# Kernel optimization log

Hardware: AMD Instinct MI355X
Metric: run time of the kernel (lower is better)

The kernel has to match this reference:

```python
"""Two layers of a hybrid decoder trunk with Griffin-style gated parallel token mixers.

Each layer:
  h   = RMSNorm(x)
  z   = h @ W_in   (single combined projection; columns split among the HGRN2 head group,
                    the sliding-window attention head group and the two branch gates)
  y_A = HGRN2 gated linear recurrence with state expansion (chunkwise), per-head RMSNorm,
        swish output gate, projected to D_MODEL
  y_B = causal sliding-window (128) GQA with QK-norm, ALiBi and learned per-head sinks,
        banded blocks, projected to D_MODEL
  x   = x + W_o (sigmoid(g_A) * y_A + sigmoid(g_B) * y_B)
  x   = x + W_down relu(W_up RMSNorm(x))^2
Input x: (BATCH, SEQ, D_MODEL) float32.  Output: (BATCH, SEQ, D_MODEL).
"""
import jax, jax.numpy as jnp
from jax import lax
import numpy as np

D_MODEL = 2048
BATCH = 2
SEQ = 16384
DEPTH = 2

HG_HEADS = 8
HG_KDIM = 128
HG_VDIM = 128
HG_QF = HG_HEADS * HG_KDIM
HG_WIDTH = HG_HEADS * HG_VDIM
HG_CHUNK = 64
AT_HEADS = 16
AT_KV_HEADS = 2
AT_HEAD_DIM = 64
AT_GROUP = AT_HEADS // AT_KV_HEADS
AT_WIDTH = AT_HEADS * AT_HEAD_DIM
AT_KV_WIDTH = AT_KV_HEADS * AT_HEAD_DIM
WINDOW = 128
BLOCK = 128
D_FF = 4 * D_MODEL
EPS = 1e-6

SPLIT_SIZES = (HG_QF, HG_QF, HG_WIDTH, HG_WIDTH, AT_WIDTH, AT_KV_WIDTH, AT_KV_WIDTH, D_MODEL, D_MODEL)
D_IN = sum(SPLIT_SIZES)


def rmsnorm(x, g):
    xf = x.astype(jnp.float32)
    y = xf * lax.rsqrt(jnp.mean(xf * xf, axis=-1, keepdims=True) + EPS)
    return (y * g.astype(jnp.float32)).astype(x.dtype)


def alibi_slopes(n):
    return jnp.asarray(2.0 ** (-8.0 * (np.arange(n, dtype=np.float32) + 1.0) / n), dtype=jnp.float32)


def hgrn2(q, f_logit, i, lb):
    """q, f_logit: (B,T,H*K); i: (B,T,H*V); lb: (H*K,) lower bound. Returns (B,T,H,V) float32."""
    bsz, t_len, _ = q.shape
    n_chunks = t_len // HG_CHUNK
    c = HG_CHUNK
    lb = lb.astype(jnp.float32)
    qf = jax.nn.silu(q.astype(jnp.float32))
    fg = lb + (1.0 - lb) * jax.nn.sigmoid(f_logit.astype(jnp.float32))
    kf = 1.0 - fg
    logf = jnp.log(fg)

    def chunks(a, d):
        return a.reshape(bsz, n_chunks, c, HG_HEADS, d).transpose(0, 1, 3, 2, 4)

    q_c = chunks(qf, HG_KDIM)
    k_c = chunks(kf, HG_KDIM)
    g_c = chunks(logf, HG_KDIM)
    v_c = chunks(i.astype(jnp.float32), HG_VDIM)
    cum = jnp.cumsum(g_c, axis=3)
    ref = cum[:, :, :, c // 2 - 1:c // 2]
    a = jnp.einsum('bnhck,bnhsk->bnhcs', q_c * jnp.exp(cum - ref), k_c * jnp.exp(ref - cum))
    causal = jnp.tril(jnp.ones((c, c), dtype=bool))
    a = jnp.where(causal, a, 0.0)
    o_intra = jnp.einsum('bnhcs,bnhsv->bnhcv', a, v_c)
    last = cum[:, :, :, -1:]
    q_out = q_c * jnp.exp(cum)
    k_state = k_c * jnp.exp(last - cum)
    decay_last = jnp.exp(last[:, :, :, 0, :])

    def step(state, xs):
        qo, ks, vs, dl = xs
        o = jnp.einsum('bhck,bhkv->bhcv', qo, state)
        state = dl[..., None] * state + jnp.einsum('bhck,bhcv->bhkv', ks, vs)
        return state, o

    xs = (jnp.moveaxis(q_out, 1, 0), jnp.moveaxis(k_state, 1, 0),
          jnp.moveaxis(v_c, 1, 0), jnp.moveaxis(decay_last, 1, 0))
    s0 = jnp.zeros((bsz, HG_HEADS, HG_KDIM, HG_VDIM), jnp.float32)
    _, o_inter = lax.scan(step, s0, xs)
    o = o_intra + jnp.moveaxis(o_inter, 0, 1)
    return o.transpose(0, 1, 3, 2, 4).reshape(bsz, t_len, HG_HEADS, HG_VDIM)


def swa_sinks(q, k, v, sinks):
    """q: (B,T,Hq,D); k, v: (B,T,Hkv,D); sinks: (Hq,). Causal window WINDOW, banded blocks."""
    bsz, t_len = q.shape[0], q.shape[1]
    nb = t_len // BLOCK
    qb = q.reshape(bsz, nb, BLOCK, AT_KV_HEADS, AT_GROUP, AT_HEAD_DIM)
    pad = jnp.zeros((bsz, BLOCK, AT_KV_HEADS, AT_HEAD_DIM), k.dtype)

    def band(a):
        ap = jnp.concatenate([pad, a], axis=1).reshape(bsz, nb + 1, BLOCK, AT_KV_HEADS, AT_HEAD_DIM)
        return jnp.concatenate([ap[:, :-1], ap[:, 1:]], axis=2)

    kb = band(k)
    vb = band(v)
    scale = AT_HEAD_DIM ** -0.5
    s = jnp.einsum('bnqhgd,bnkhd->bnhgqk', qb, kb).astype(jnp.float32) * scale
    qi = jnp.arange(BLOCK)[:, None]
    kj = jnp.arange(2 * BLOCK)[None, :]
    dist = qi + BLOCK - kj
    in_band = (dist >= 0) & (dist < WINDOW)
    blk = jnp.arange(nb)[:, None, None]
    valid = in_band[None] & ((blk > 0) | (kj[None] >= BLOCK))
    slopes = alibi_slopes(AT_HEADS)
    bias = -slopes[:, None, None] * dist.astype(jnp.float32)[None]
    s = s + bias.reshape(AT_KV_HEADS, AT_GROUP, BLOCK, 2 * BLOCK)[None, None]
    s = jnp.where(valid[None, :, None, None], s, -jnp.inf)
    sink = sinks.astype(jnp.float32).reshape(AT_KV_HEADS, AT_GROUP)[None, None, :, :, None, None]
    m = jnp.maximum(jnp.max(s, axis=-1, keepdims=True), sink)
    p = jnp.exp(s - m)
    p = p / (jnp.sum(p, axis=-1, keepdims=True) + jnp.exp(sink - m))
    o = jnp.einsum('bnhgqk,bnkhd->bnqhgd', p.astype(v.dtype), vb)
    return o.reshape(bsz, t_len, AT_WIDTH)


def setup_inputs(seed: int = 0) -> dict:
    key = jax.random.key(seed)
    ks = jax.random.split(key, 14)
    f32 = jnp.float32
    L = DEPTH
    return {
        "x": jax.random.normal(ks[0], (BATCH, SEQ, D_MODEL), f32),
        "norm_mix": 1.0 + 0.1 * jax.random.normal(ks[1], (L, D_MODEL), f32),
        "w_in": jax.random.normal(ks[2], (L, D_MODEL, D_IN), f32) * D_MODEL ** -0.5,
        "lb_logits": 0.5 * jax.random.normal(ks[3], (L, HG_QF), f32),
        "hg_norm": 1.0 + 0.1 * jax.random.normal(ks[4], (L, HG_VDIM), f32),
        "q_norm": 1.0 + 0.1 * jax.random.normal(ks[5], (L, AT_HEAD_DIM), f32),
        "k_norm": 1.0 + 0.1 * jax.random.normal(ks[6], (L, AT_HEAD_DIM), f32),
        "sinks": 0.5 * jax.random.normal(ks[7], (L, AT_HEADS), f32),
        "w_hg_out": jax.random.normal(ks[8], (L, HG_WIDTH, D_MODEL), f32) * HG_WIDTH ** -0.5,
        "w_at_out": jax.random.normal(ks[9], (L, AT_WIDTH, D_MODEL), f32) * AT_WIDTH ** -0.5,
        "w_out": jax.random.normal(ks[10], (L, D_MODEL, D_MODEL), f32) * D_MODEL ** -0.5,
        "norm_ffn": 1.0 + 0.1 * jax.random.normal(ks[11], (L, D_MODEL), f32),
        "w_up": jax.random.normal(ks[12], (L, D_MODEL, D_FF), f32) * D_MODEL ** -0.5,
        "w_down": jax.random.normal(ks[13], (L, D_FF, D_MODEL), f32) * (0.5 * D_FF ** -0.5),
    }


def reference(x, norm_mix, w_in, lb_logits, hg_norm, q_norm, k_norm, sinks,
              w_hg_out, w_at_out, w_out, norm_ffn, w_up, w_down):
    bsz, t_len, _ = x.shape
    lbp = jax.nn.softmax(lb_logits.astype(jnp.float32), axis=0)
    lower_bounds = jnp.cumsum(lbp, axis=0) - lbp[0:1]
    offsets = [int(v) for v in np.cumsum(SPLIT_SIZES)[:-1]]
    for l in range(DEPTH):
        h = rmsnorm(x, norm_mix[l])
        z = h @ w_in[l]
        hq, hf, hi, hgate, aq, ak, av, g_hg, g_at = jnp.split(z, offsets, axis=-1)
        o_hg = hgrn2(hq, hf, hi, lower_bounds[l]).astype(x.dtype)
        o_hg = rmsnorm(o_hg, hg_norm[l]) * jax.nn.silu(hgate.reshape(bsz, t_len, HG_HEADS, HG_VDIM))
        y_hg = o_hg.reshape(bsz, t_len, HG_WIDTH) @ w_hg_out[l]
        qa = rmsnorm(aq.reshape(bsz, t_len, AT_HEADS, AT_HEAD_DIM), q_norm[l])
        ka = rmsnorm(ak.reshape(bsz, t_len, AT_KV_HEADS, AT_HEAD_DIM), k_norm[l])
        va = av.reshape(bsz, t_len, AT_KV_HEADS, AT_HEAD_DIM)
        y_at = swa_sinks(qa, ka, va, sinks[l]) @ w_at_out[l]
        mixed = jax.nn.sigmoid(g_hg) * y_hg + jax.nn.sigmoid(g_at) * y_at
        x = x + mixed @ w_out[l]
        h2 = rmsnorm(x, norm_ffn[l])
        x = x + jnp.square(jax.nn.relu(h2 @ w_up[l])) @ w_down[l]
    return x
```

## Files before the change

kernel.hip:

```cpp
#include <hip/hip_runtime.h>
#include <hip/hip_cooperative_groups.h>
#include <cstdio>
#include <cstdint>
namespace cg = cooperative_groups;
namespace pg8 {
#define PG8_LAS __attribute__((address_space(3)))
typedef unsigned short bf16_t;
typedef short bf16x8 __attribute__((ext_vector_type(8)));
typedef float f32x4 __attribute__((ext_vector_type(4)));
typedef unsigned u32x4 __attribute__((ext_vector_type(4)));
constexpr int BM = 256, BK = 64, HALF = 128, HTB = HALF * BK * 2  , STAGE_BYTES = 8 * HTB, NXCD = 8, WGM = 8;

__host__ __device__ __forceinline__ int lds_byte(int r, int c) { const int st = (r >> 4) * 2 + (c >> 5), rr = r & 15, cc = c & 31, ob = rr * 64 + cc * 2; return st * 1024 + (ob ^ (((ob >> 9) & 1) << 5)); }
__host__ __device__ __forceinline__ void stage_rc(int b, int& R, int& C) { const int st = b / 1024, sb = b % 1024, swz = sb ^ (((sb >> 9) & 1) << 5); R = (st >> 1) * 16 + swz / 64; C = (st & 1) * 32 + (swz % 64) / 2; }
__host__ __device__ __forceinline__ int perm32(int rho) { const int n = rho >> 4, i = rho & 15; return 8 * (i >> 2) + 4 * n + (i & 3); }

struct Unit { int pm, pn; };
struct Gemm { const bf16_t* A; const bf16_t* Bt; int M, N, K; };

struct StaticOrder {
    int nM, nN, nwg, G, c, rep;
    __host__ __device__ void init(int M, int N, int G_, int c_, int rep_ = 1) { nM = M / BM; nN = N / BM; nwg = nM * nN; G = G_; c = c_; rep = rep_; }
    __host__ __device__ bool next(int i, Unit& u) const {
        int L = i * G + c; if (L >= nwg * rep) return false; if (L >= nwg) L -= nwg;
        int wgid = (int)L; { const int q = nwg / NXCD, r = nwg % NXCD, xcd = wgid % NXCD, off = wgid / NXCD; wgid = (xcd < r ? xcd * (q + 1) : r * (q + 1) + (xcd - r) * q) + off; }
        const int nig = WGM * nN, gid = wgid / nig, fm = gid * WGM, gsz = (nM - fm) < WGM ? (nM - fm) : WGM;
        u.pm = fm + ((wgid % nig) % gsz); u.pn = (wgid % nig) / gsz; return true;
    }
    __device__ __forceinline__ void a_ready(const Unit&) const {}
    __device__ __forceinline__ void done(const Unit&) const {}
};
__device__ __forceinline__ unsigned cvt_pk_bf16(float lo, float hi) { unsigned r; asm volatile("v_cvt_pk_bf16_f32 %0, %1, %2" : "=v"(r) : "v"(lo), "v"(hi)); return r; }
typedef float f32x2 __attribute__((ext_vector_type(2)));
template <class Epi, class Sched, bool ALIGN_EPI = false, bool SP2 = false>
__device__ __forceinline__ void gemm_phase(PG8_LAS unsigned char* lds, const Gemm g, const Sched& S, const Epi& E, int tid_in) {
    int tid_ = tid_in; asm volatile("" : "+v"(tid_));
    const int tid = tid_, wid = __builtin_amdgcn_readfirstlane(tid >> 6), lane = tid & 63, wr = wid >> 2, wc = wid & 3, fr = lane & 15, fq = lane >> 4;
    const int K = g.K, nt = K / BK;
    unsigned voffA[2], voffB[2];
// ... 152 lines not shown

constexpr int LDS_BYTES = 147456;
#ifndef PH
#define PH 0xFFFF
#endif
#define ON(k) ((PH >> (k)) & 1)
#ifndef REP_G1
#define REP_G1 1
#endif
#ifndef REP_G5
#define REP_G5 1
#endif
#ifndef REP_G23
#define REP_G23 1
#endif
#ifndef REP_P0
#define REP_P0 1
#endif
#ifndef XSYNC
#define XSYNC 0
#endif
#ifndef REP_HA
#define REP_HA 1
#endif

namespace pg8 {
struct EpiIn {
    static constexpr bool PERM = true, AFTER_DRAIN = false;
    const float* rs; const float* lb; unsigned char* Z;
    __device__ __forceinline__ void operator()(const f32x4 (&acc)[2][2][4][2], const Unit& u, int wr, int wc, int fr, int fq) const {
// ... 54 lines not shown
        for (int ai = 0; ai < 2; ++ai)
#pragma unroll
            for (int m = 0; m < 4; ++m) { const size_t off = (size_t)(row0 + ai * HALF + m * 16) * 2048 + col0;
#pragma unroll
                for (int bj = 0; bj < 2; ++bj) { const u32x4 g = *(const u32x4*)(gate + off + bj * HALF);
                    f32x4 v0 = acc[ai][bj][m][0], v1 = acc[ai][bj][m][1];
                    v0[0] *= bflo(g.x); v0[1] *= bfhi(g.x); v0[2] *= bflo(g.y); v0[3] *= bfhi(g.y); v1[0] *= bflo(g.z); v1[1] *= bfhi(g.z); v1[2] *= bflo(g.w); v1[3] *= bfhi(g.w);
                    if (MODE == 1) { const u32x4 t = *(const u32x4*)(t1 + off + bj * HALF);
                        v0[0] += bflo(t.x); v0[1] += bfhi(t.x); v0[2] += bflo(t.y); v0[3] += bfhi(t.y); v1[0] += bflo(t.z); v1[1] += bfhi(t.z); v1[2] += bflo(t.w); v1[3] += bfhi(t.w); }
                    u32x4 w; w.x = cvt_pk_bf16(v0[0], v0[1]); w.y = cvt_pk_bf16(v0[2], v0[3]); w.z = cvt_pk_bf16(v1[0], v1[1]); w.w = cvt_pk_bf16(v1[2], v1[3]);
                    *(u32x4*)(dst + off + bj * HALF) = w; } }
    }
};
struct EpiRes {
    static constexpr bool PERM = true, AFTER_DRAIN = false;
    const float* resid; float* out; bf16_t* xb; float* part;
    __device__ __forceinline__ void operator()(const f32x4 (&acc)[2][2][4][2], const Unit& u, int wr, int wc, int fr, int fq) const {
        const int row0 = u.pm * BM + wr * 64 + fr, col0 = u.pn * BM + wc * 32 + 8 * fq;
#pragma unroll
        for (int ai = 0; ai < 2; ++ai)
#pragma unroll
            for (int m = 0; m < 4; ++m) { const int row = row0 + ai * HALF + m * 16; const size_t off = (size_t)row * 2048 + col0; float ss = 0.f;
#pragma unroll
                for (int bj = 0; bj < 2; ++bj) { const f32x4 r0 = *(const f32x4*)(resid + off + bj * HALF), r1 = *(const f32x4*)(resid + off + bj * HALF + 4);
                    const f32x4 o0 = r0 + acc[ai][bj][m][0], o1 = r1 + acc[ai][bj][m][1];
                    *(f32x4*)(out + off + bj * HALF) = o0; *(f32x4*)(out + off + bj * HALF + 4) = o1;
                    if (xb) { ss += (o0[0] * o0[0] + o0[1] * o0[1]) + (o0[2] * o0[2] + o0[3] * o0[3]) + (o1[0] * o1[0] + o1[1] * o1[1]) + (o1[2] * o1[2] + o1[3] * o1[3]);
                        u32x4 w; w.x = cvt_pk_bf16(o0[0], o0[1]); w.y = cvt_pk_bf16(o0[2], o0[3]); w.z = cvt_pk_bf16(o1[0], o1[1]); w.w = cvt_pk_bf16(o1[2], o1[3]);
                        *(u32x4*)(xb + off + bj * HALF) = w; } }
                if (xb) { ss += __shfl_xor(ss, 16); ss += __shfl_xor(ss, 32); if (fq == 0) part[(size_t)row * 32 + u.pn * 4 + wc] = ss; } }
    }
};
struct EpiUp {
    static constexpr bool PERM = true, AFTER_DRAIN = false;
    const float* rs; bf16_t* dst;
    __device__ __forceinline__ void operator()(const f32x4 (&acc)[2][2][4][2], const Unit& u, int wr, int wc, int fr, int fq) const {
        const int row0 = u.pm * BM + wr * 64 + fr, col0 = u.pn * BM + wc * 32 + 8 * fq;
#pragma unroll
        for (int ai = 0; ai < 2; ++ai)
#pragma unroll
            for (int m = 0; m < 4; ++m) { const int row = row0 + ai * HALF + m * 16; const float s = rs[row]; bf16_t* rp = dst + (size_t)row * DFF + col0;
#pragma unroll
                for (int bj = 0; bj < 2; ++bj) { f32x4 v0 = acc[ai][bj][m][0] * s, v1 = acc[ai][bj][m][1] * s;
#pragma unroll
                    for (int e = 0; e < 4; ++e) { const float a = fmaxf(v0[e], 0.f), b = fmaxf(v1[e], 0.f); v0[e] = a * a; v1[e] = b * b; }
// ... 136 lines not shown
        }
        const float inv = 1.f / l;
#pragma unroll
        for (int j = 0; j < 8; ++j) { u32x4 w; w.x = pk2(o[j * 8 + 0] * inv, o[j * 8 + 1] * inv); w.y = pk2(o[j * 8 + 2] * inv, o[j * 8 + 3] * inv); w.z = pk2(o[j * 8 + 4] * inv, o[j * 8 + 5] * inv); w.w = pk2(o[j * 8 + 6] * inv, o[j * 8 + 7] * inv);
            *(u32x4*)(qp + j * 8) = w; }
    }
}

typedef short bf16x8 __attribute__((ext_vector_type(8)));
typedef float f32x2 __attribute__((ext_vector_type(2)));
#define MFMA16(a, b, c) __builtin_amdgcn_mfma_f32_16x16x32_bf16((a), (b), (c), 0, 0, 0)
constexpr int HL_CUM = 0, HL_ABUF = 0, HL_TOT = 32768, HL_REF = 34816, HL_QT = 35840, HL_KST = HL_QT, HL_KT = HL_QT + 17408, HL_QO = HL_KT + 17408,
              HL_VT = HL_QO + 17408, HL_ST = HL_VT + 18432, HL_SS = HL_ST + 34816, HL_END = HL_SS + 512;
static_assert(HL_END <= LDS_BYTES, "HGRN2 LDS map");
struct Prep { float cum[16]; float lf[16]; float ref, last; };
__device__ __forceinline__ void hg_step1(LAS unsigned char* lds, const float* __restrict__ LOGF, const bf16* __restrict__ VI, size_t tok0, int h, int tid, Prep& P) {
    const int k = tid & 127, seg = tid >> 7;
    const float* lp = LOGF + (tok0 + 16 * seg) * 1024 + h * 128 + k;
    const bf16* vp = VI + (tok0 + 16 * seg) * 1024 + h * 128 + k;
    unsigned vv[16];
#pragma unroll
    for (int i = 0; i < 16; ++i) { P.lf[i] = lp[i * 1024]; vv[i] = vp[i * 1024]; }
    float run = 0.f;
#pragma unroll
    for (int i = 0; i < 16; ++i) { run += P.lf[i]; P.cum[i] = run; }
    LAS float* TOT = (LAS float*)(lds + HL_TOT);
    TOT[seg * 128 + k] = run;
    u32x4 w0, w1;
    w0.x = vv[0] | (vv[1] << 16); w0.y = vv[2] | (vv[3] << 16); w0.z = vv[4] | (vv[5] << 16); w0.w = vv[6] | (vv[7] << 16);
    w1.x = vv[8] | (vv[9] << 16); w1.y = vv[10] | (vv[11] << 16); w1.z = vv[12] | (vv[13] << 16); w1.w = vv[14] | (vv[15] << 16);
    *(LAS u32x4*)(lds + HL_VT + (k * 72 + 16 * seg) * 2) = w0; *(LAS u32x4*)(lds + HL_VT + (k * 72 + 16 * seg) * 2 + 16) = w1;
    __syncthreads();
    const float t0 = TOT[k], t1 = TOT[128 + k], t2 = TOT[256 + k], t3 = TOT[384 + k];
    const float off = seg == 0 ? 0.f : seg == 1 ? t0 : seg == 2 ? t0 + t1 : (t0 + t1) + t2;
#pragma unroll
    for (int i = 0; i < 16; ++i) P.cum[i] += off;
    P.ref = t0 + t1; P.last = (t0 + t1) + (t2 + t3);
}
__device__ __forceinline__ void hgrn_a_item(LAS unsigned char* lds, const float* __restrict__ LOGF, const bf16* __restrict__ VI, bf16* __restrict__ UT, float* __restrict__ D, int item, int tid) {
    const int h = item & 7; const size_t tok0 = (size_t)(item >> 3) * 64;
    Prep P; hg_step1(lds, LOGF, VI, tok0, h, tid, P);
    const int k = tid & 127, seg = tid >> 7;
    unsigned pk[8];
#pragma unroll
    for (int i = 0; i < 8; ++i) { const float a = (1.f - __expf(P.lf[2 * i])) * __expf(P.last - P.cum[2 * i]), b = (1.f - __expf(P.lf[2 * i + 1])) * __expf(P.last - P.cum[2 * i + 1]); pk[i] = pk2(a, b); }
    *(LAS u32x4*)(lds + HL_KST + (k * 72 + 16 * seg) * 2) = (u32x4){pk[0], pk[1], pk[2], pk[3]};
    *(LAS u32x4*)(lds + HL_KST + (k * 72 + 16 * seg) * 2 + 16) = (u32x4){pk[4], pk[5], pk[6], pk[7]};
    if (seg == 0) D[(size_t)item * 128 + k] = __expf(P.last);
    __syncthreads();
    const int lane = tid & 63, w = tid >> 6, r = lane & 15, q = lane >> 4;
    bf16x8 af[2];
#pragma unroll
    for (int ks = 0; ks < 2; ++ks) af[ks] = *(const LAS bf16x8*)(lds + HL_KST + ((16 * w + r) * 72 + 32 * ks + 8 * q) * 2);
    bf16* ut = UT + (size_t)item * 16384;
#pragma unroll
    for (int nt = 0; nt < 8; ++nt) { f32x4 acc = {0.f, 0.f, 0.f, 0.f};
#pragma unroll
        for (int ks = 0; ks < 2; ++ks) { const bf16x8 bfr = *(const LAS bf16x8*)(lds + HL_VT + ((16 * nt + r) * 72 + 32 * ks + 8 * q) * 2); acc = MFMA16(af[ks], bfr, acc); }
        u32x2 o; o.x = pk2(acc[0], acc[1]); o.y = pk2(acc[2], acc[3]);
        *(u32x2*)(ut + (16 * nt + r) * 128 + 16 * w + 4 * q) = o; }
    __syncthreads();
}
__device__ __forceinline__ void hgrn_scan(bf16* UT, const float* __restrict__ D, int gtid, int NT) {
    for (int e = gtid; e < 16 * 8192; e += NT) {
        const int bh = e >> 13, off = (e & 8191) * 2, b = bh >> 3, h = bh & 7, k = off & 127;
        unsigned* up = (unsigned*)(UT + ((size_t)(b * 256) * 8 + h) * 16384 + off);
        const float* dp = D + ((size_t)(b * 256) * 8 + h) * 128 + k;
        float s0 = 0.f, s1 = 0.f;
        for (int n = 0; n < 256; n += 8) {
            unsigned u[8]; f32x2 d[8];
#pragma unroll
            for (int j = 0; j < 8; ++j) { u[j] = up[(size_t)(n + j) * 65536]; d[j] = *(const f32x2*)(dp + (size_t)(n + j) * 1024); }
#pragma unroll
            for (int j = 0; j < 8; ++j) { up[(size_t)(n + j) * 65536] = pk2(s0, s1); s0 = d[j].x * s0 + bflo(u[j]); s1 = d[j].y * s1 + bfhi(u[j]); }
        }
    }
}
__device__ __forceinline__ void hgrn_c_item(LAS unsigned char* lds, const bf16* __restrict__ QF, const float* __restrict__ LOGF, const bf16* __restrict__ VI, const bf16* __restrict__ ST,
                                            bf16* HGATE, const float* __restrict__ hn, int item, int tid) {
    const int h = item & 7; const size_t tok0 = (size_t)(item >> 3) * 64;
    Prep P; hg_step1(lds, LOGF, VI, tok0, h, tid, P);
    {
        const int k = tid & 127, seg = tid >> 7;
        LAS float* CUM = (LAS float*)(lds + HL_CUM);
#pragma unroll
        for (int i = 0; i < 16; ++i) CUM[(16 * seg + i) * 128 + k] = P.cum[i];
        if (seg == 0) ((LAS float*)(lds + HL_REF))[k] = P.ref;
        const u32x4* sg = (const u32x4*)(ST + (size_t)item * 16384);
#pragma unroll
        for (int j = 0; j < 4; ++j) { const int idx = tid + 512 * j, v = idx >> 4, c = idx & 15; *(LAS u32x4*)(lds + HL_ST + (v * 136 + c * 8) * 2) = sg[idx]; }
    }
    __syncthreads();
    {
        const int t = tid >> 3, k0 = 16 * (tid & 7); const size_t go = (tok0 + t) * 1024 + h * 128 + k0;
        f32x4 lf[4], cm[4], rf[4]; u32x4 qv[2];
#pragma unroll
        for (int j = 0; j < 4; ++j) { lf[j] = *(const f32x4*)(LOGF + go + 4 * j); cm[j] = *(const LAS f32x4*)(lds + HL_CUM + (t * 128 + k0 + 4 * j) * 4); rf[j] = *(const LAS f32x4*)(lds + HL_REF + (k0 + 4 * j) * 4); }
        qv[0] = *(const u32x4*)(QF + go); qv[1] = *(const u32x4*)(QF + go + 8);
        unsigned pq[8], pkk[8], po[8];
#pragma unroll
        for (int j = 0; j < 8; ++j) {
            const unsigned qw = qv[j >> 2][j & 3]; const float q0 = bflo(qw), q1 = bfhi(qw);
            const int e0 = 2 * j, e1 = 2 * j + 1;
            const float c0 = cm[e0 >> 2][e0 & 3], c1 = cm[e1 >> 2][e1 & 3], r0 = rf[e0 >> 2][e0 & 3], r1 = rf[e1 >> 2][e1 & 3];
            const float kf0 = 1.f - __expf(lf[e0 >> 2][e0 & 3]), kf1 = 1.f - __expf(lf[e1 >> 2][e1 & 3]);
            pq[j] = pk2(q0 * __expf(c0 - r0), q1 * __expf(c1 - r1));
            pkk[j] = pk2(kf0 * __expf(r0 - c0), kf1 * __expf(r1 - c1));
            po[j] = pk2(q0 * __expf(c0), q1 * __expf(c1));
        }
        const int lo = (t * 136 + k0) * 2;
        *(LAS u32x4*)(lds + HL_QT + lo) = (u32x4){pq[0], pq[1], pq[2], pq[3]}; *(LAS u32x4*)(lds + HL_QT + lo + 16) = (u32x4){pq[4], pq[5], pq[6], pq[7]};
        *(LAS u32x4*)(lds + HL_KT + lo) = (u32x4){pkk[0], pkk[1], pkk[2], pkk[3]}; *(LAS u32x4*)(lds + HL_KT + lo + 16) = (u32x4){pkk[4], pkk[5], pkk[6], pkk[7]};
        *(LAS u32x4*)(lds + HL_QO + lo) = (u32x4){po[0], po[1], po[2], po[3]}; *(LAS u32x4*)(lds + HL_QO + lo + 16) = (u32x4){po[4], po[5], po[6], po[7]};
    }
    __syncthreads();
    const int lane = tid & 63, w = tid >> 6, r = lane & 15, q = lane >> 4, nt = w & 3, vh = w >> 2;
    {
#pragma unroll
        for (int mm = 0; mm < 2; ++mm) { const int mt = vh * 2 + mm; f32x4 acc = {0.f, 0.f, 0.f, 0.f};
            if (mt <= nt) {
// ... 15 lines not shown
        f32x4 acc[4]; float ss = 0.f;
#pragma unroll
        for (int j = 0; j < 4; ++j) { const int vt = 4 * vh + j; acc[j] = (f32x4){0.f, 0.f, 0.f, 0.f};
#pragma unroll
            for (int ks = 0; ks < 2; ++ks) { const bf16x8 a = *(const LAS bf16x8*)(lds + HL_VT + ((16 * vt + r) * 72 + 32 * ks + 8 * q) * 2); acc[j] = MFMA16(a, bA[ks], acc[j]); }
#pragma unroll
            for (int ks = 0; ks < 4; ++ks) { const bf16x8 a = *(const LAS bf16x8*)(lds + HL_ST + ((16 * vt + r) * 136 + 32 * ks + 8 * q) * 2); acc[j] = MFMA16(a, bQ[ks], acc[j]); }
            ss += (acc[j][0] * acc[j][0] + acc[j][1] * acc[j][1]) + (acc[j][2] * acc[j][2] + acc[j][3] * acc[j][3]); }
        ss += __shfl_xor(ss, 16); ss += __shfl_xor(ss, 32);
        LAS float* SS = (LAS float*)(lds + HL_SS);
        if (q == 0) SS[vh * 64 + 16 * nt + r] = ss;
        __syncthreads();
        const float rr = rsqrtf((SS[16 * nt + r] + SS[64 + 16 * nt + r]) * (1.f / 128.f) + EPSF);
        bf16* hp = HGATE + (tok0 + 16 * nt + r) * 1024 + h * 128;
#pragma unroll
        for (int j = 0; j < 4; ++j) { const int vb = 16 * (4 * vh + j) + 4 * q; const f32x4 g = *(const f32x4*)(hn + vb); const u32x2 hg = *(const u32x2*)(hp + vb);
            u32x2 o; o.x = pk2(acc[j][0] * rr * g[0] * bflo(hg.x), acc[j][1] * rr * g[1] * bfhi(hg.x)); o.y = pk2(acc[j][2] * rr * g[2] * bflo(hg.y), acc[j][3] * rr * g[3] * bfhi(hg.y));
            *(u32x2*)(hp + vb) = o; }
    }
    __syncthreads();
}

constexpr int AL_K = 0, AL_VT = 208 * 144, AL_END = AL_VT + 64 * 432;
static_assert(AL_END <= LDS_BYTES, "attention LDS map");
__device__ __forceinline__ void attn_item(LAS unsigned char* lds, bf16* AQ, const bf16* __restrict__ AKV, const float* __restrict__ sinks, int item, int tid) {
    const int b = item >> 9, kvh = (item >> 8) & 1, qb = item & 255, t0 = qb * 64;
    const size_t tokb = (size_t)b * SEQ;
#pragma unroll
    for (int j = 0; j < 3; ++j) { const int idx = tid + 512 * j, key = idx >> 3, c = idx & 7, s = t0 - 128 + key; u32x4 v = {0u, 0u, 0u, 0u};
        if (s >= 0) v = *(const u32x4*)(AKV + (tokb + s) * 256 + kvh * 64 + c * 8);
        *(LAS u32x4*)(lds + AL_K + (key * 72 + c * 8) * 2) = v; }
    {
        const int d = tid & 63, kseg = tid >> 6; unsigned vv[24];
#pragma unroll
        for (int i = 0; i < 24; ++i) { const int s = t0 - 128 + 24 * kseg + i; vv[i] = s >= 0 ? (unsigned)AKV[(tokb + s) * 256 + 128 + kvh * 64 + d] : 0u; }
#pragma unroll
        for (int j = 0; j < 3; ++j) { u32x4 w; w.x = vv[8 * j] | (vv[8 * j + 1] << 16); w.y = vv[8 * j + 2] | (vv[8 * j + 3] << 16); w.z = vv[8 * j + 4] | (vv[8 * j + 5] << 16); w.w = vv[8 * j + 6] | (vv[8 * j + 7] << 16);
            *(LAS u32x4*)(lds + AL_VT + (d * 216 + 24 * kseg + 8 * j) * 2) = w; }
        if (kseg == 0) { *(LAS u32x4*)(lds + AL_VT + (d * 216 + 192) * 2) = (u32x4){0u, 0u, 0u, 0u}; *(LAS u32x4*)(lds + AL_VT + (d * 216 + 200) * 2) = (u32x4){0u, 0u, 0u, 0u}; }
    }
// ... 28 lines not shown
        f32x4 o[4];
#pragma unroll
        for (int dt = 0; dt < 4; ++dt) o[dt] = (f32x4){0.f, 0.f, 0.f, 0.f};
#pragma unroll
        for (int kp = 0; kp < 5; ++kp) {
            const u32x4 pw = {pk2(s[2 * kp][0], s[2 * kp][1]), pk2(s[2 * kp][2], s[2 * kp][3]), pk2(s[2 * kp + 1][0], s[2 * kp + 1][1]), pk2(s[2 * kp + 1][2], s[2 * kp + 1][3])};
            const bf16x8 pb = __builtin_bit_cast(bf16x8, pw);
#pragma unroll
            for (int dt = 0; dt < 4; ++dt) {
                const u32x2 lo = *(const LAS u32x2*)(lds + AL_VT + ((16 * dt + r) * 216 + 16 * (qt + 2 * kp) + 4 * quad) * 2), hi = *(const LAS u32x2*)(lds + AL_VT + ((16 * dt + r) * 216 + 16 * (qt + 2 * kp + 1) + 4 * quad) * 2);
                const u32x4 vw = {lo.x, lo.y, hi.x, hi.y};
                o[dt] = MFMA16(__builtin_bit_cast(bf16x8, vw), pb, o[dt]); }
        }
#pragma unroll
        for (int dt = 0; dt < 4; ++dt) { u32x2 wv; wv.x = pk2(o[dt][0] * inv, o[dt][1] * inv); wv.y = pk2(o[dt][2] * inv, o[dt][3] * inv);
            *(u32x2*)(qbase + (size_t)iq * 1024 + 16 * dt + 4 * quad) = wv; }
    }
    __syncthreads();
}

__device__ __forceinline__ void rowstats_pass(const float* __restrict__ part, float* __restrict__ rs, int gtid, int NT) {
    for (int r = gtid; r < MTOK; r += NT) { const f32x4* p = (const f32x4*)(part + (size_t)r * 32); float s = 0.f;
#pragma unroll
        for (int j = 0; j < 8; ++j) { const f32x4 v = p[j]; s += (v[0] + v[1]) + (v[2] + v[3]); }
        rs[r] = rsqrtf(s * (1.f / DM) + EPSF); }
}

#define XB_TMO      128
#define XB_XCNT(j)  (256  + 64 * (j))
#define XB_XSUB(j)  (1280 + 64 * (j))
#define XB_XGEN(j)  (2304 + 64 * (j))
// ... 108 lines not shown
            for (int j = 0; j < 8; ++j) { v[j] = xr[64 * j]; s += (v[j][0] * v[j][0] + v[j][1] * v[j][1]) + (v[j][2] * v[j][2] + v[j][3] * v[j][3]); }
            s = wave_sum(s);
            if (lane == 0) RS[m] = rsqrtf(s * (1.f / DM) + EPSF);
            u32x2* o8 = (u32x2*)(XB + (size_t)m * DM) + lane;
#pragma unroll
            for (int j = 0; j < 8; ++j) { u32x2 w; w.x = pk2(v[j][0], v[j][1]); w.y = pk2(v[j][2], v[j][3]); o8[64 * j] = w; }
        }
    }
    grid.sync();

    for (int l = 0; l < 2; ++l) {
        if (ON(1)) {
            KArgsP ka = kargs();
            pg8::Gemm g{(const bf16*)(ka->ws + WS_XB), WL(W_IN), MTOK, DIN, DM}; pg8::StaticOrder S; S.init(MTOK, DIN, G, bx, REP_G1);
            pg8::EpiIn E{(const float*)(ka->ws + WS_RS), (const float*)(ka->ws + WS_LB) + l * 1024, ka->ws + WS_Z};
            pg8::gemm_phase<pg8::EpiIn, pg8::StaticOrder, true, true>(lds, g, S, E, MYTID());
        }
        GSYNC();
#if XSYNC > 0
        { int nx = XSYNC; asm volatile("" : "+s"(nx));
#pragma unroll 1
          for (int i = 0; i < nx; ++i) GSYNC(); }
#endif
        {
            KArgsP ka = kargs(); TIDS
#if REP_HA > 1
            int nha = REP_HA; asm volatile("" : "+s"(nha));
#pragma unroll 1
            for (int rha = 0; rha < nha; ++rha)
#endif
            if (ON(2)) for (int item = bx; item < 4096; item += G) hgrn_a_item(lds, (const float*)ZP(Z_LOGF), (const bf16*)ZP(Z_VI), (bf16*)(ka->ws + WS_XB), (float*)(ka->ws + WS_PART), item, tid);
            if (ON(3)) qk_norm_pass((bf16*)ZP(Z_AQ), (bf16*)ZP(Z_AKV), ka->q_norm + l * 64, ka->k_norm + l * 64, gtid, NT);
        }
        GSYNC();
        {
            KArgsP ka = kargs(); TIDS
            if (ON(2)) hgrn_scan((bf16*)(ka->ws + WS_XB), (const float*)(ka->ws + WS_PART), gtid, NT);
            if (ON(5)) for (int item = bx; item < 1024; item += G) attn_item(lds, (bf16*)ZP(Z_AQ), (const bf16*)ZP(Z_AKV), ka->sinks + l * 16, item, tid);
        }
        GSYNC();
        {
            KArgsP ka = kargs(); TIDS
            if (ON(4)) for (int item = bx; item < 4096; item += G) hgrn_c_item(lds, (const bf16*)ZP(Z_QF), (const float*)ZP(Z_LOGF), (const bf16*)ZP(Z_VI), (const bf16*)(ka->ws + WS_XB), (bf16*)ZP(Z_HGATE), ka->hg_norm + l * 128, item, tid);
        }
        GSYNC();
        if (ON(6)) {
            KArgsP ka = kargs();
            pg8::Gemm g{(const bf16*)ZP(Z_HGATE), WL(W_HG), MTOK, DM, HGW}; pg8::StaticOrder S; S.init(MTOK, DM, G, bx, REP_G23);
            pg8::EpiGate<0> E{(const bf16*)ZP(Z_GH), nullptr, (bf16*)ZP(Z_T1)};
            pg8::gemm_phase<pg8::EpiGate<0>, pg8::StaticOrder, true, true>(lds, g, S, E, MYTID());
        }
        if (ON(7)) {
            KArgsP ka = kargs();
            pg8::Gemm g{(const bf16*)ZP(Z_AQ), WL(W_AT), MTOK, DM, ATW}; pg8::StaticOrder S; S.init(MTOK, DM, G, bx, REP_G23);
            pg8::EpiGate<1> E{(const bf16*)ZP(Z_GA), (const bf16*)ZP(Z_T1), (bf16*)ZP(Z_MIX)};
            pg8::gemm_phase<pg8::EpiGate<1>, pg8::StaticOrder, true, true>(lds, g, S, E, MYTID());
        }
        GSYNC();
        if (ON(8)) {
            KArgsP ka = kargs();
            pg8::Gemm g{(const bf16*)ZP(Z_MIX), WL(W_OUT), MTOK, DM, DM}; pg8::StaticOrder S; S.init(MTOK, DM, G, bx);
            pg8::EpiRes E{l == 0 ? ka->x : (const float*)ka->out, ka->out, (bf16*)(ka->ws + WS_XB), (float*)(ka->ws + WS_PART)};
            pg8::gemm_phase<pg8::EpiRes, pg8::StaticOrder, true, true>(lds, g, S, E, MYTID());
        }
        GSYNC();
        { KArgsP ka = kargs(); TIDS rowstats_pass((const float*)(ka->ws + WS_PART), (float*)(ka->ws + WS_RS), gtid, NT); }
        GSYNC();
        if (ON(9)) {
            KArgsP ka = kargs();
            pg8::Gemm g{(const bf16*)(ka->ws + WS_XB), WL(W_UP), MTOK, DFF, DM}; pg8::StaticOrder S; S.init(MTOK, DFF, G, bx, REP_G5);
            pg8::EpiUp E{(const float*)(ka->ws + WS_RS), (bf16*)ZP(Z_U)};
            pg8::gemm_phase<pg8::EpiUp, pg8::StaticOrder, true, true>(lds, g, S, E, MYTID());
        }
        GSYNC();
        if (ON(10)) {
            KArgsP ka = kargs();
            pg8::Gemm g{(const bf16*)ZP(Z_U), WL(W_DN), MTOK, DM, DFF}; pg8::StaticOrder S; S.init(MTOK, DM, G, bx);
            pg8::EpiRes E{ka->out, ka->out, l == 0 ? (bf16*)(ka->ws + WS_XB) : nullptr, (float*)(ka->ws + WS_PART)};
            pg8::gemm_phase<pg8::EpiRes, pg8::StaticOrder, true, true>(lds, g, S, E, MYTID());
        }
        if (l == 0) { GSYNC(); { KArgsP ka = kargs(); TIDS rowstats_pass((const float*)(ka->ws + WS_PART), (float*)(ka->ws + WS_RS), gtid, NT); } GSYNC(); }
    }
}

extern "C" void kernel_launch(void* const* d_in, const int* in_sizes, int n_in, void* d_out, int out_size, void* d_ws, size_t ws_size, hipStream_t stream) {
    static int grid = 0;
    if (grid == 0) {
        if (n_in != 14 || out_size != MTOK * DM || ws_size < WS_END) { fprintf(stderr, "kernel_launch: unexpected shapes (n_in %d out %d ws %zu need %zu)\n", n_in, out_size, ws_size, (size_t)WS_END); grid = -1; return; }
        int dev = 0, cus = 0, per_cu = 0;
        (void)hipGetDevice(&dev); (void)hipDeviceGetAttribute(&cus, hipDeviceAttributeMultiprocessorCount, dev);
        if (hipFuncSetAttribute((const void*)fwd_mega, hipFuncAttributeMaxDynamicSharedMemorySize, LDS_BYTES) != hipSuccess) { fprintf(stderr, "hipFuncSetAttribute failed\n"); grid = -1; return; }
        if (hipOccupancyMaxActiveBlocksPerMultiprocessor(&per_cu, (const void*)fwd_mega, 512, LDS_BYTES) != hipSuccess || per_cu < 1) { fprintf(stderr, "occupancy query: %d\n", per_cu); per_cu = 1; }
        (void)hipGetLastError();
        grid = cus * 1;
// ... 13 lines not shown
```

Measured before the change: 8.431 ms.

## Keep residual stream in bf16, hoist HGRN global loads, relocate scan buffers

The residual stream now lives in the bf16 XB buffer rather than fp32 out. Only the final down-projection writes fp32 output, which cuts residual read and write traffic but adds bf16 rounding error that accumulates across the residual adds. HGRN chunk kernels issue all of their global loads up front into register structs, the prefix scan gets a deeper unroll with a separate destination pointer, and the scan scratch moves into the output buffer. Several new compile-time knobs (REP_G46, PG_ALIGN and others) are added, all defaulting to the previous behaviour.

```diff
diff --git a/kernel.hip b/kernel.hip
--- a/kernel.hip
+++ b/kernel.hip
@@ -15,14 +15,14 @@
 __host__ __device__ __forceinline__ void stage_rc(int b, int& R, int& C) { const int st = b / 1024, sb = b % 1024, swz = sb ^ (((sb >> 9) & 1) << 5); R = (st >> 1) * 16 + swz / 64; C = (st & 1) * 32 + (swz % 64) / 2; }
 __host__ __device__ __forceinline__ int perm32(int rho) { const int n = rho >> 4, i = rho & 15; return 8 * (i >> 2) + 4 * n + (i & 3); }
 
-struct Unit { int pm, pn; };
+struct Unit { int pm, pn, pass; };
 struct Gemm { const bf16_t* A; const bf16_t* Bt; int M, N, K; };
 
 struct StaticOrder {
     int nM, nN, nwg, G, c, rep;
     __host__ __device__ void init(int M, int N, int G_, int c_, int rep_ = 1) { nM = M / BM; nN = N / BM; nwg = nM * nN; G = G_; c = c_; rep = rep_; }
     __host__ __device__ bool next(int i, Unit& u) const {
-        int L = i * G + c; if (L >= nwg * rep) return false; if (L >= nwg) L -= nwg;
+        int L = i * G + c; if (L >= nwg * rep) return false; u.pass = 0; if (L >= nwg) { L -= nwg; u.pass = 1; }
         int wgid = (int)L; { const int q = nwg / NXCD, r = nwg % NXCD, xcd = wgid % NXCD, off = wgid / NXCD; wgid = (xcd < r ? xcd * (q + 1) : r * (q + 1) + (xcd - r) * q) + off; }
         const int nig = WGM * nN, gid = wgid / nig, fm = gid * WGM, gsz = (nM - fm) < WGM ? (nM - fm) : WGM;
         u.pm = fm + ((wgid % nig) % gsz); u.pn = (wgid % nig) / gsz; return true;
@@ -205,6 +205,18 @@
 #ifndef REP_G23
 #define REP_G23 1
 #endif
+#ifndef PG_ALIGN
+#define PG_ALIGN true
+#endif
+#ifndef PG_SP2
+#define PG_SP2 true
+#endif
+#ifndef REP_G46
+#define REP_G46 1
+#endif
+#ifndef REP_MIX
+#define REP_MIX 0
+#endif
 #ifndef REP_P0
 #define REP_P0 1
 #endif
@@ -289,21 +301,23 @@
 };
 struct EpiRes {
     static constexpr bool PERM = true, AFTER_DRAIN = false;
-    const float* resid; float* out; bf16_t* xb; float* part;
+    const bf16_t* resid; float* outf; bf16_t* xb; float* part;
     __device__ __forceinline__ void operator()(const f32x4 (&acc)[2][2][4][2], const Unit& u, int wr, int wc, int fr, int fq) const {
+        if (REP_G46 > 1 && u.pass == 0) return;
         const int row0 = u.pm * BM + wr * 64 + fr, col0 = u.pn * BM + wc * 32 + 8 * fq;
 #pragma unroll
         for (int ai = 0; ai < 2; ++ai)
 #pragma unroll
             for (int m = 0; m < 4; ++m) { const int row = row0 + ai * HALF + m * 16; const size_t off = (size_t)row * 2048 + col0; float ss = 0.f;
 #pragma unroll
-                for (int bj = 0; bj < 2; ++bj) { const f32x4 r0 = *(const f32x4*)(resid + off + bj * HALF), r1 = *(const f32x4*)(resid + off + bj * HALF + 4);
-                    const f32x4 o0 = r0 + acc[ai][bj][m][0], o1 = r1 + acc[ai][bj][m][1];
-                    *(f32x4*)(out + off + bj * HALF) = o0; *(f32x4*)(out + off + bj * HALF + 4) = o1;
-                    if (xb) { ss += (o0[0] * o0[0] + o0[1] * o0[1]) + (o0[2] * o0[2] + o0[3] * o0[3]) + (o1[0] * o1[0] + o1[1] * o1[1]) + (o1[2] * o1[2] + o1[3] * o1[3]);
+                for (int bj = 0; bj < 2; ++bj) { const u32x4 rw = *(const u32x4*)(resid + off + bj * HALF);
+                    f32x4 o0 = acc[ai][bj][m][0], o1 = acc[ai][bj][m][1];
+                    o0[0] += bflo(rw.x); o0[1] += bfhi(rw.x); o0[2] += bflo(rw.y); o0[3] += bfhi(rw.y); o1[0] += bflo(rw.z); o1[1] += bfhi(rw.z); o1[2] += bflo(rw.w); o1[3] += bfhi(rw.w);
+                    if (outf) { *(f32x4*)(outf + off + bj * HALF) = o0; *(f32x4*)(outf + off + bj * HALF + 4) = o1; }
+                    else { ss += (o0[0] * o0[0] + o0[1] * o0[1]) + (o0[2] * o0[2] + o0[3] * o0[3]) + (o1[0] * o1[0] + o1[1] * o1[1]) + (o1[2] * o1[2] + o1[3] * o1[3]);
                         u32x4 w; w.x = cvt_pk_bf16(o0[0], o0[1]); w.y = cvt_pk_bf16(o0[2], o0[3]); w.z = cvt_pk_bf16(o1[0], o1[1]); w.w = cvt_pk_bf16(o1[2], o1[3]);
                         *(u32x4*)(xb + off + bj * HALF) = w; } }
-                if (xb) { ss += __shfl_xor(ss, 16); ss += __shfl_xor(ss, 32); if (fq == 0) part[(size_t)row * 32 + u.pn * 4 + wc] = ss; } }
+                if (!outf) { ss += __shfl_xor(ss, 16); ss += __shfl_xor(ss, 32); if (fq == 0) part[(size_t)row * 32 + u.pn * 4 + wc] = ss; } }
     }
 };
 struct EpiUp {
@@ -470,21 +484,25 @@
               HL_VT = HL_QO + 17408, HL_ST = HL_VT + 18432, HL_SS = HL_ST + 34816, HL_END = HL_SS + 512;
 static_assert(HL_END <= LDS_BYTES, "HGRN2 LDS map");
 struct Prep { float cum[16]; float lf[16]; float ref, last; };
-__device__ __forceinline__ void hg_step1(LAS unsigned char* lds, const float* __restrict__ LOGF, const bf16* __restrict__ VI, size_t tok0, int h, int tid, Prep& P) {
-    const int k = tid & 127, seg = tid >> 7;
+struct ALoads { float lf[16]; unsigned vv[16]; };
+struct CLoads { ALoads a; u32x4 st[4]; f32x4 lfR[4]; u32x4 qR[2]; u32x2 hg[4]; };
+__device__ __forceinline__ void hg_issue1(ALoads& L, const float* __restrict__ LOGF, const bf16* __restrict__ VI, int item, int tid) {
+    const int h = item & 7, k = tid & 127, seg = tid >> 7; const size_t tok0 = (size_t)(item >> 3) * 64;
     const float* lp = LOGF + (tok0 + 16 * seg) * 1024 + h * 128 + k;
     const bf16* vp = VI + (tok0 + 16 * seg) * 1024 + h * 128 + k;
-    unsigned vv[16];
-#pragma unroll
-    for (int i = 0; i < 16; ++i) { P.lf[i] = lp[i * 1024]; vv[i] = vp[i * 1024]; }
+#pragma unroll
+    for (int i = 0; i < 16; ++i) { L.lf[i] = lp[i * 1024]; L.vv[i] = vp[i * 1024]; }
+}
+__device__ __forceinline__ void hg_step1(LAS unsigned char* lds, const ALoads& L, int tid, Prep& P) {
+    const int k = tid & 127, seg = tid >> 7;
     float run = 0.f;
 #pragma unroll
-    for (int i = 0; i < 16; ++i) { run += P.lf[i]; P.cum[i] = run; }
+    for (int i = 0; i < 16; ++i) { P.lf[i] = L.lf[i]; run += L.lf[i]; P.cum[i] = run; }
     LAS float* TOT = (LAS float*)(lds + HL_TOT);
     TOT[seg * 128 + k] = run;
     u32x4 w0, w1;
-    w0.x = vv[0] | (vv[1] << 16); w0.y = vv[2] | (vv[3] << 16); w0.z = vv[4] | (vv[5] << 16); w0.w = vv[6] | (vv[7] << 16);
-    w1.x = vv[8] | (vv[9] << 16); w1.y = vv[10] | (vv[11] << 16); w1.z = vv[12] | (vv[13] << 16); w1.w = vv[14] | (vv[15] << 16);
+    w0.x = L.vv[0] | (L.vv[1] << 16); w0.y = L.vv[2] | (L.vv[3] << 16); w0.z = L.vv[4] | (L.vv[5] << 16); w0.w = L.vv[6] | (L.vv[7] << 16);
+    w1.x = L.vv[8] | (L.vv[9] << 16); w1.y = L.vv[10] | (L.vv[11] << 16); w1.z = L.vv[12] | (L.vv[13] << 16); w1.w = L.vv[14] | (L.vv[15] << 16);
     *(LAS u32x4*)(lds + HL_VT + (k * 72 + 16 * seg) * 2) = w0; *(LAS u32x4*)(lds + HL_VT + (k * 72 + 16 * seg) * 2 + 16) = w1;
     __syncthreads();
     const float t0 = TOT[k], t1 = TOT[128 + k], t2 = TOT[256 + k], t3 = TOT[384 + k];
@@ -493,9 +511,9 @@
     for (int i = 0; i < 16; ++i) P.cum[i] += off;
     P.ref = t0 + t1; P.last = (t0 + t1) + (t2 + t3);
 }
-__device__ __forceinline__ void hgrn_a_item(LAS unsigned char* lds, const float* __restrict__ LOGF, const bf16* __restrict__ VI, bf16* __restrict__ UT, float* __restrict__ D, int item, int tid) {
-    const int h = item & 7; const size_t tok0 = (size_t)(item >> 3) * 64;
-    Prep P; hg_step1(lds, LOGF, VI, tok0, h, tid, P);
+__device__ __forceinline__ void hgrn_a_item(LAS unsigned char* lds, ALoads& L, const float* __restrict__ LOGF, const bf16* __restrict__ VI, bf16* __restrict__ UT, float* __restrict__ D, int item, int next, int tid) {
+    (void)next; hg_issue1(L, LOGF, VI, item, tid);
+    Prep P; hg_step1(lds, L, tid, P);
     const int k = tid & 127, seg = tid >> 7;
     unsigned pk[8];
 #pragma unroll
@@ -517,49 +535,66 @@
         *(u32x2*)(ut + (16 * nt + r) * 128 + 16 * w + 4 * q) = o; }
     __syncthreads();
 }
-__device__ __forceinline__ void hgrn_scan(bf16* UT, const float* __restrict__ D, int gtid, int NT) {
+__device__ __forceinline__ void hgrn_scan(bf16* UT, bf16* SDST, const float* __restrict__ D, int gtid, int NT) {
     for (int e = gtid; e < 16 * 8192; e += NT) {
         const int bh = e >> 13, off = (e & 8191) * 2, b = bh >> 3, h = bh & 7, k = off & 127;
         unsigned* up = (unsigned*)(UT + ((size_t)(b * 256) * 8 + h) * 16384 + off);
+        unsigned* sp = (unsigned*)(SDST + ((size_t)(b * 256) * 8 + h) * 16384 + off);
         const float* dp = D + ((size_t)(b * 256) * 8 + h) * 128 + k;
         float s0 = 0.f, s1 = 0.f;
-        for (int n = 0; n < 256; n += 8) {
-            unsigned u[8]; f32x2 d[8];
-#pragma unroll
-            for (int j = 0; j < 8; ++j) { u[j] = up[(size_t)(n + j) * 65536]; d[j] = *(const f32x2*)(dp + (size_t)(n + j) * 1024); }
-#pragma unroll
-            for (int j = 0; j < 8; ++j) { up[(size_t)(n + j) * 65536] = pk2(s0, s1); s0 = d[j].x * s0 + bflo(u[j]); s1 = d[j].y * s1 + bfhi(u[j]); }
-        }
-    }
-}
-__device__ __forceinline__ void hgrn_c_item(LAS unsigned char* lds, const bf16* __restrict__ QF, const float* __restrict__ LOGF, const bf16* __restrict__ VI, const bf16* __restrict__ ST,
-                                            bf16* HGATE, const float* __restrict__ hn, int item, int tid) {
+        for (int n = 0; n < 256; n += 16) {
+            unsigned u[16]; f32x2 d[16];
+#pragma unroll
+            for (int j = 0; j < 16; ++j) { u[j] = up[(size_t)(n + j) * 65536]; d[j] = *(const f32x2*)(dp + (size_t)(n + j) * 1024); }
+#pragma unroll
+            for (int j = 0; j < 16; ++j) { sp[(size_t)(n + j) * 65536] = pk2(s0, s1); s0 = d[j].x * s0 + bflo(u[j]); s1 = d[j].y * s1 + bfhi(u[j]); }
+        }
+    }
+}
+__device__ __forceinline__ void hgc_issue_st(CLoads& L, const bf16* __restrict__ ST, int item, int tid) {
+    const u32x4* sg = (const u32x4*)(ST + (size_t)item * 16384);
+#pragma unroll
+    for (int j = 0; j < 4; ++j) L.st[j] = sg[tid + 512 * j];
+}
+__device__ __forceinline__ void hgc_issue_r(CLoads& L, const bf16* __restrict__ QF, const float* __restrict__ LOGF, int item, int tid) {
+    const int h = item & 7, t = tid >> 3, k0 = 16 * (tid & 7); const size_t go = ((size_t)(item >> 3) * 64 + t) * 1024 + h * 128 + k0;
+#pragma unroll
+    for (int j = 0; j < 4; ++j) L.lfR[j] = *(const f32x4*)(LOGF + go + 4 * j);
+    L.qR[0] = *(const u32x4*)(QF + go); L.qR[1] = *(const u32x4*)(QF + go + 8);
+}
+__device__ __forceinline__ void hgc_issue_hg(CLoads& L, const bf16* HGATE, int item, int tid) {
+    const int h = item & 7, lane = tid & 63, w = tid >> 6, r = lane & 15, q = lane >> 4, nt = w & 3, vh = w >> 2;
+    const bf16* hp = HGATE + ((size_t)(item >> 3) * 64 + 16 * nt + r) * 1024 + h * 128;
+#pragma unroll
+    for (int j = 0; j < 4; ++j) L.hg[j] = *(const u32x2*)(hp + 16 * (4 * vh + j) + 4 * q);
+}
+__device__ __forceinline__ void hgrn_c_item(LAS unsigned char* lds, CLoads& L, const bf16* __restrict__ QF, const float* __restrict__ LOGF, const bf16* __restrict__ VI, const bf16* __restrict__ ST,
+                                            bf16* HGATE, bf16* HDST, const float* __restrict__ hn, int item, int next, int tid) {
     const int h = item & 7; const size_t tok0 = (size_t)(item >> 3) * 64;
-    Prep P; hg_step1(lds, LOGF, VI, tok0, h, tid, P);
+    (void)next; hg_issue1(L.a, LOGF, VI, item, tid); hgc_issue_st(L, ST, item, tid); hgc_issue_r(L, QF, LOGF, item, tid); hgc_issue_hg(L, HGATE, item, tid);
+    Prep P; hg_step1(lds, L.a, tid, P);
     {
         const int k = tid & 127, seg = tid >> 7;
         LAS float* CUM = (LAS float*)(lds + HL_CUM);
 #pragma unroll
         for (int i = 0; i < 16; ++i) CUM[(16 * seg + i) * 128 + k] = P.cum[i];
         if (seg == 0) ((LAS float*)(lds + HL_REF))[k] = P.ref;
-        const u32x4* sg = (const u32x4*)(ST + (size_t)item * 16384);
-#pragma unroll
-        for (int j = 0; j < 4; ++j) { const int idx = tid + 512 * j, v = idx >> 4, c = idx & 15; *(LAS u32x4*)(lds + HL_ST + (v * 136 + c * 8) * 2) = sg[idx]; }
+#pragma unroll
+        for (int j = 0; j < 4; ++j) { const int idx = tid + 512 * j, v = idx >> 4, c = idx & 15; *(LAS u32x4*)(lds + HL_ST + (v * 136 + c * 8) * 2) = L.st[j]; }
     }
     __syncthreads();
     {
-        const int t = tid >> 3, k0 = 16 * (tid & 7); const size_t go = (tok0 + t) * 1024 + h * 128 + k0;
-        f32x4 lf[4], cm[4], rf[4]; u32x4 qv[2];
-#pragma unroll
-        for (int j = 0; j < 4; ++j) { lf[j] = *(const f32x4*)(LOGF + go + 4 * j); cm[j] = *(const LAS f32x4*)(lds + HL_CUM + (t * 128 + k0 + 4 * j) * 4); rf[j] = *(const LAS f32x4*)(lds + HL_REF + (k0 + 4 * j) * 4); }
-        qv[0] = *(const u32x4*)(QF + go); qv[1] = *(const u32x4*)(QF + go + 8);
+        const int t = tid >> 3, k0 = 16 * (tid & 7);
+        f32x4 cm[4], rf[4];
+#pragma unroll
+        for (int j = 0; j < 4; ++j) { cm[j] = *(const LAS f32x4*)(lds + HL_CUM + (t * 128 + k0 + 4 * j) * 4); rf[j] = *(const LAS f32x4*)(lds + HL_REF + (k0 + 4 * j) * 4); }
         unsigned pq[8], pkk[8], po[8];
 #pragma unroll
         for (int j = 0; j < 8; ++j) {
-            const unsigned qw = qv[j >> 2][j & 3]; const float q0 = bflo(qw), q1 = bfhi(qw);
+            const unsigned qw = L.qR[j >> 2][j & 3]; const float q0 = bflo(qw), q1 = bfhi(qw);
             const int e0 = 2 * j, e1 = 2 * j + 1;
             const float c0 = cm[e0 >> 2][e0 & 3], c1 = cm[e1 >> 2][e1 & 3], r0 = rf[e0 >> 2][e0 & 3], r1 = rf[e1 >> 2][e1 & 3];
-            const float kf0 = 1.f - __expf(lf[e0 >> 2][e0 & 3]), kf1 = 1.f - __expf(lf[e1 >> 2][e1 & 3]);
+            const float kf0 = 1.f - __expf(L.lfR[e0 >> 2][e0 & 3]), kf1 = 1.f - __expf(L.lfR[e1 >> 2][e1 & 3]);
             pq[j] = pk2(q0 * __expf(c0 - r0), q1 * __expf(c1 - r1));
             pkk[j] = pk2(kf0 * __expf(r0 - c0), kf1 * __expf(r1 - c1));
             po[j] = pk2(q0 * __expf(c0), q1 * __expf(c1));
@@ -605,16 +640,16 @@
         const float rr = rsqrtf((SS[16 * nt + r] + SS[64 + 16 * nt + r]) * (1.f / 128.f) + EPSF);
         bf16* hp = HGATE + (tok0 + 16 * nt + r) * 1024 + h * 128;
 #pragma unroll
-        for (int j = 0; j < 4; ++j) { const int vb = 16 * (4 * vh + j) + 4 * q; const f32x4 g = *(const f32x4*)(hn + vb); const u32x2 hg = *(const u32x2*)(hp + vb);
+        for (int j = 0; j < 4; ++j) { const int vb = 16 * (4 * vh + j) + 4 * q; const f32x4 g = *(const f32x4*)(hn + vb); const u32x2 hg = L.hg[j];
             u32x2 o; o.x = pk2(acc[j][0] * rr * g[0] * bflo(hg.x), acc[j][1] * rr * g[1] * bfhi(hg.x)); o.y = pk2(acc[j][2] * rr * g[2] * bflo(hg.y), acc[j][3] * rr * g[3] * bfhi(hg.y));
-            *(u32x2*)(hp + vb) = o; }
+            *(u32x2*)(HDST + (hp - HGATE) + vb) = o; }
     }
     __syncthreads();
 }
 
 constexpr int AL_K = 0, AL_VT = 208 * 144, AL_END = AL_VT + 64 * 432;
 static_assert(AL_END <= LDS_BYTES, "attention LDS map");
-__device__ __forceinline__ void attn_item(LAS unsigned char* lds, bf16* AQ, const bf16* __restrict__ AKV, const float* __restrict__ sinks, int item, int tid) {
+__device__ __forceinline__ void attn_item(LAS unsigned char* lds, bf16* AQ, bf16* ODST, const bf16* __restrict__ AKV, const float* __restrict__ sinks, int item, int tid) {
     const int b = item >> 9, kvh = (item >> 8) & 1, qb = item & 255, t0 = qb * 64;
     const size_t tokb = (size_t)b * SEQ;
 #pragma unroll
@@ -673,7 +708,7 @@
         }
 #pragma unroll
         for (int dt = 0; dt < 4; ++dt) { u32x2 wv; wv.x = pk2(o[dt][0] * inv, o[dt][1] * inv); wv.y = pk2(o[dt][2] * inv, o[dt][3] * inv);
-            *(u32x2*)(qbase + (size_t)iq * 1024 + 16 * dt + 4 * quad) = wv; }
+            *(u32x2*)(ODST + (qbase - AQ) + (size_t)iq * 1024 + 16 * dt + 4 * quad) = wv; }
     }
     __syncthreads();
 }
@@ -812,7 +847,7 @@
             KArgsP ka = kargs();
             pg8::Gemm g{(const bf16*)(ka->ws + WS_XB), WL(W_IN), MTOK, DIN, DM}; pg8::StaticOrder S; S.init(MTOK, DIN, G, bx, REP_G1);
             pg8::EpiIn E{(const float*)(ka->ws + WS_RS), (const float*)(ka->ws + WS_LB) + l * 1024, ka->ws + WS_Z};
-            pg8::gemm_phase<pg8::EpiIn, pg8::StaticOrder, true, true>(lds, g, S, E, MYTID());
+            pg8::gemm_phase<pg8::EpiIn, pg8::StaticOrder, PG_ALIGN, PG_SP2>(lds, g, S, E, MYTID());
         }
         GSYNC();
 #if XSYNC > 0
@@ -827,39 +862,41 @@
 #pragma unroll 1
             for (int rha = 0; rha < nha; ++rha)
 #endif
-            if (ON(2)) for (int item = bx; item < 4096; item += G) hgrn_a_item(lds, (const float*)ZP(Z_LOGF), (const bf16*)ZP(Z_VI), (bf16*)(ka->ws + WS_XB), (float*)(ka->ws + WS_PART), item, tid);
+            if (ON(2)) { ALoads L;
+                for (int item = bx; item < 4096; item += G) hgrn_a_item(lds, L, (const float*)ZP(Z_LOGF), (const bf16*)ZP(Z_VI), (bf16*)ka->out, (float*)(ka->ws + WS_PART), item, item + G < 4096 ? item + G : -1, tid); }
             if (ON(3)) qk_norm_pass((bf16*)ZP(Z_AQ), (bf16*)ZP(Z_AKV), ka->q_norm + l * 64, ka->k_norm + l * 64, gtid, NT);
         }
         GSYNC();
         {
             KArgsP ka = kargs(); TIDS
-            if (ON(2)) hgrn_scan((bf16*)(ka->ws + WS_XB), (const float*)(ka->ws + WS_PART), gtid, NT);
-            if (ON(5)) for (int item = bx; item < 1024; item += G) attn_item(lds, (bf16*)ZP(Z_AQ), (const bf16*)ZP(Z_AKV), ka->sinks + l * 16, item, tid);
+            if (ON(2)) hgrn_scan((bf16*)ka->out, (bf16*)ka->out, (const float*)(ka->ws + WS_PART), gtid, NT);
+            if (ON(5)) for (int item = bx; item < 1024; item += G) attn_item(lds, (bf16*)ZP(Z_AQ), (bf16*)ZP(Z_AQ), (const bf16*)ZP(Z_AKV), ka->sinks + l * 16, item, tid);
         }
         GSYNC();
         {
             KArgsP ka = kargs(); TIDS
-            if (ON(4)) for (int item = bx; item < 4096; item += G) hgrn_c_item(lds, (const bf16*)ZP(Z_QF), (const float*)ZP(Z_LOGF), (const bf16*)ZP(Z_VI), (const bf16*)(ka->ws + WS_XB), (bf16*)ZP(Z_HGATE), ka->hg_norm + l * 128, item, tid);
+            if (ON(4)) { CLoads L;
+                for (int item = bx; item < 4096; item += G) hgrn_c_item(lds, L, (const bf16*)ZP(Z_QF), (const float*)ZP(Z_LOGF), (const bf16*)ZP(Z_VI), (const bf16*)ka->out, (bf16*)ZP(Z_HGATE), (bf16*)ZP(Z_HGATE), ka->hg_norm + l * 128, item, item + G < 4096 ? item + G : -1, tid); }
         }
         GSYNC();
         if (ON(6)) {
             KArgsP ka = kargs();
             pg8::Gemm g{(const bf16*)ZP(Z_HGATE), WL(W_HG), MTOK, DM, HGW}; pg8::StaticOrder S; S.init(MTOK, DM, G, bx, REP_G23);
             pg8::EpiGate<0> E{(const bf16*)ZP(Z_GH), nullptr, (bf16*)ZP(Z_T1)};
-            pg8::gemm_phase<pg8::EpiGate<0>, pg8::StaticOrder, true, true>(lds, g, S, E, MYTID());
+            pg8::gemm_phase<pg8::EpiGate<0>, pg8::StaticOrder, PG_ALIGN, PG_SP2>(lds, g, S, E, MYTID());
         }
         if (ON(7)) {
             KArgsP ka = kargs();
             pg8::Gemm g{(const bf16*)ZP(Z_AQ), WL(W_AT), MTOK, DM, ATW}; pg8::StaticOrder S; S.init(MTOK, DM, G, bx, REP_G23);
             pg8::EpiGate<1> E{(const bf16*)ZP(Z_GA), (const bf16*)ZP(Z_T1), (bf16*)ZP(Z_MIX)};
-            pg8::gemm_phase<pg8::EpiGate<1>, pg8::StaticOrder, true, true>(lds, g, S, E, MYTID());
+            pg8::gemm_phase<pg8::EpiGate<1>, pg8::StaticOrder, PG_ALIGN, PG_SP2>(lds, g, S, E, MYTID());
         }
         GSYNC();
         if (ON(8)) {
             KArgsP ka = kargs();
-            pg8::Gemm g{(const bf16*)ZP(Z_MIX), WL(W_OUT), MTOK, DM, DM}; pg8::StaticOrder S; S.init(MTOK, DM, G, bx);
-            pg8::EpiRes E{l == 0 ? ka->x : (const float*)ka->out, ka->out, (bf16*)(ka->ws + WS_XB), (float*)(ka->ws + WS_PART)};
-            pg8::gemm_phase<pg8::EpiRes, pg8::StaticOrder, true, true>(lds, g, S, E, MYTID());
+            pg8::Gemm g{(const bf16*)ZP(Z_MIX), WL(W_OUT), MTOK, DM, DM}; pg8::StaticOrder S; S.init(MTOK, DM, G, bx, REP_G46);
+            pg8::EpiRes E{(const bf16*)(ka->ws + WS_XB), nullptr, (bf16*)(ka->ws + WS_XB), (float*)(ka->ws + WS_PART)};
+            pg8::gemm_phase<pg8::EpiRes, pg8::StaticOrder, PG_ALIGN, PG_SP2>(lds, g, S, E, MYTID());
         }
         GSYNC();
         { KArgsP ka = kargs(); TIDS rowstats_pass((const float*)(ka->ws + WS_PART), (float*)(ka->ws + WS_RS), gtid, NT); }
@@ -868,14 +905,14 @@
             KArgsP ka = kargs();
             pg8::Gemm g{(const bf16*)(ka->ws + WS_XB), WL(W_UP), MTOK, DFF, DM}; pg8::StaticOrder S; S.init(MTOK, DFF, G, bx, REP_G5);
             pg8::EpiUp E{(const float*)(ka->ws + WS_RS), (bf16*)ZP(Z_U)};
-            pg8::gemm_phase<pg8::EpiUp, pg8::StaticOrder, true, true>(lds, g, S, E, MYTID());
+            pg8::gemm_phase<pg8::EpiUp, pg8::StaticOrder, PG_ALIGN, PG_SP2>(lds, g, S, E, MYTID());
         }
         GSYNC();
         if (ON(10)) {
             KArgsP ka = kargs();
-            pg8::Gemm g{(const bf16*)ZP(Z_U), WL(W_DN), MTOK, DM, DFF}; pg8::StaticOrder S; S.init(MTOK, DM, G, bx);
-            pg8::EpiRes E{ka->out, ka->out, l == 0 ? (bf16*)(ka->ws + WS_XB) : nullptr, (float*)(ka->ws + WS_PART)};
-            pg8::gemm_phase<pg8::EpiRes, pg8::StaticOrder, true, true>(lds, g, S, E, MYTID());
+            pg8::Gemm g{(const bf16*)ZP(Z_U), WL(W_DN), MTOK, DM, DFF}; pg8::StaticOrder S; S.init(MTOK, DM, G, bx, REP_G46);
+            pg8::EpiRes E{(const bf16*)(ka->ws + WS_XB), l == 0 ? nullptr : ka->out, (bf16*)(ka->ws + WS_XB), (float*)(ka->ws + WS_PART)};
+            pg8::gemm_phase<pg8::EpiRes, pg8::StaticOrder, PG_ALIGN, PG_SP2>(lds, g, S, E, MYTID());
         }
         if (l == 0) { GSYNC(); { KArgsP ka = kargs(); TIDS rowstats_pass((const float*)(ka->ws + WS_PART), (float*)(ka->ws + WS_RS), gtid, NT); } GSYNC(); }
     }
```

New measurement: 8.183 ms. 1.03x faster.
